# Optimization experiments

Measured on AMD Instinct MI355X. Metric: run time of the kernel, lower is better.

## Reference

```python
"""Two layers of a hybrid diffusion / flow-matching backbone over latent tokens.

Each layer (weights shared between the context prefix and the latent tokens):
  1. macaron half-step SwiGLU FFN (residual weight 1/2), adaLN-modulated
  2. parallel head-group token mixing from ONE combined input projection:
       - 12 heads of 2-D neighbourhood attention (min(8,ROWS) x 16 clamped window,
         learned per-head 2-D relative position bias, QK-norm); latent queries see
         their window keys plus all context keys in one softmax; context queries
         see all context keys
       - 4 channel groups of FNet Fourier mixing (real part of the 2-D DFT over
         (positions, group channels)), followed by a per-group linear map
     outputs concatenated over head groups into ONE output projection
  3. macaron half-step SwiGLU FFN (residual weight 1/2), adaLN-modulated
Latent tokens are modulated by c, context tokens by the learned vector c_ctx.

Inputs:  x (BATCH, SEQ, D_MODEL), c (BATCH, D_MODEL), ctx (BATCH, CTX_LEN, D_MODEL),
         c_ctx (D_MODEL,), per-layer weights stacked on a leading DEPTH axis.
Output:  latent stream (BATCH, SEQ, D_MODEL).
"""
import jax, jax.numpy as jnp
from jax import lax

D_MODEL = 2048
BATCH = 4
SEQ = 2048
DEPTH = 2

CTX_LEN = 256
GRID_W = 64
HEAD_DIM = 128
D_MIX = D_MODEL
N_NA_HEADS = 12
NA_WIDTH = N_NA_HEADS * HEAD_DIM
N_FOUR_GROUPS = 4
FOUR_DIM = 128
FOUR_WIDTH = N_FOUR_GROUPS * FOUR_DIM
IN_WIDTH = 3 * NA_WIDTH + FOUR_WIDTH
WIN_ROWS = 8
WIN_COLS = 16
D_FF = 5632
N_MOD = 9
EPS = 1e-6


def _rms(x, w):
    xf = x.astype(jnp.float32)
    y = xf * lax.rsqrt(jnp.mean(xf * xf, axis=-1, keepdims=True) + EPS)
    return (y * w.astype(jnp.float32)).astype(x.dtype)


def _modulate(xn, shift, scale):
    return xn * (1 + scale) + shift


def _swiglu(h, wi, wo):
    g, u = jnp.split(h @ wi, 2, axis=-1)
    return (jax.nn.silu(g) * u) @ wo


def _heads(t, gain=None):
    B, L, _ = t.shape
    t = t.reshape(B, L, N_NA_HEADS, HEAD_DIM)
    return t if gain is None else _rms(t, gain)


def _fourier(f, w_four):
    B, L, _ = f.shape
    fg = f.reshape(B, L, N_FOUR_GROUPS, FOUR_DIM).transpose(0, 2, 1, 3).astype(jnp.float32)
    mixed = jnp.fft.fft2(fg, axes=(-2, -1), norm="ortho").real.astype(f.dtype)
    out = jnp.einsum('bglc,gcd->blgd', mixed, w_four)
    return out.reshape(B, L, FOUR_WIDTH)


def _ctx_attn(qc, kc, vc):
    B, L, H, Dh = qc.shape
    s = jnp.einsum('bqhd,bkhd->bhqk', qc, kc).astype(jnp.float32) * (Dh ** -0.5)
    p = jax.nn.softmax(s, axis=-1).astype(vc.dtype)
    return jnp.einsum('bhqk,bkhd->bqhd', p, vc).reshape(B, L, H * Dh)


def _na_latent(q, k, v, kc, vc, rpb, rows):
    B, N, H, Dh = q.shape
    kh = min(WIN_ROWS, rows)
    kw = WIN_COLS

    def grid(t):
        return t.reshape(B, rows, GRID_W, H, Dh).transpose(0, 3, 1, 2, 4)

    qg, kg, vg = grid(q), grid(k), grid(v)
    r = jnp.arange(rows)
    row_start = jnp.clip(r - kh // 2, 0, rows - kh)
    row_idx = row_start[:, None] + jnp.arange(kh)
    k_rows = jnp.take(kg, row_idx, axis=2)
    v_rows = jnp.take(vg, row_idx, axis=2)

    col = jnp.arange(GRID_W)
    col_start = jnp.clip(col - kw // 2, 0, GRID_W - kw)
    col_in = (col[None, :] >= col_start[:, None]) & (col[None, :] < col_start[:, None] + kw)
    dr = row_idx - r[:, None] + (WIN_ROWS - 1)
    dc = jnp.clip(col[None, :] - col[:, None], -(kw - 1), kw - 1) + (WIN_COLS - 1)
    bias = rpb[:, dr[:, None, :, None], dc[None, :, None, :]]

    scale = Dh ** -0.5
    s_win = jnp.einsum('bhrqd,bhrikd->bhrqik', qg, k_rows).astype(jnp.float32) * scale \
        + bias.astype(jnp.float32)
    s_win = jnp.where(col_in[:, None, :], s_win, -jnp.inf)
    s_ctx = jnp.einsum('bhrqd,bchd->bhrqc', qg, kc).astype(jnp.float32) * scale
    s = jnp.concatenate([s_win.reshape(B, H, rows, GRID_W, kh * GRID_W), s_ctx], axis=-1)
    p = jax.nn.softmax(s, axis=-1).astype(v.dtype)
    p_win = p[..., :kh * GRID_W].reshape(B, H, rows, GRID_W, kh, GRID_W)
    p_ctx = p[..., kh * GRID_W:]
    o = jnp.einsum('bhrqik,bhrikd->bhrqd', p_win, v_rows) \
        + jnp.einsum('bhrqc,bchd->bhrqd', p_ctx, vc)
    return o.transpose(0, 2, 3, 1, 4).reshape(B, N, H * Dh)


def setup_inputs(seed: int = 0) -> dict:
    key = jax.random.key(seed)
    ks = jax.random.split(key, 17)

    def nrm(k, shape, s):
        return jax.random.normal(k, shape, jnp.float32) * s

    return {
        "x": nrm(ks[0], (BATCH, SEQ, D_MODEL), 1.0),
        "c": nrm(ks[1], (BATCH, D_MODEL), 1.0),
        "ctx": nrm(ks[2], (BATCH, CTX_LEN, D_MODEL), 1.0),
        "c_ctx": nrm(ks[3], (D_MODEL,), 1.0),
        "w_mod": nrm(ks[4], (DEPTH, D_MODEL, N_MOD * D_MODEL), 0.5 * D_MODEL ** -0.5),
        "b_mod": nrm(ks[5], (DEPTH, N_MOD * D_MODEL), 0.02),
        "norm_w": 1.0 + nrm(ks[6], (DEPTH, 3, D_MODEL), 0.1),
        "ffn1_wi": nrm(ks[7], (DEPTH, D_MODEL, 2 * D_FF), D_MODEL ** -0.5),
        "ffn1_wo": nrm(ks[8], (DEPTH, D_FF, D_MODEL), D_FF ** -0.5),
        "w_in": nrm(ks[9], (DEPTH, D_MODEL, IN_WIDTH), D_MODEL ** -0.5),
        "q_norm_w": 1.0 + nrm(ks[10], (DEPTH, HEAD_DIM), 0.1),
        "k_norm_w": 1.0 + nrm(ks[11], (DEPTH, HEAD_DIM), 0.1),
        "rpb": nrm(ks[12], (DEPTH, N_NA_HEADS, 2 * WIN_ROWS - 1, 2 * WIN_COLS - 1), 0.5),
        "w_four": nrm(ks[13], (DEPTH, N_FOUR_GROUPS, FOUR_DIM, FOUR_DIM), FOUR_DIM ** -0.5),
        "w_out": nrm(ks[14], (DEPTH, D_MIX, D_MODEL), D_MIX ** -0.5),
        "ffn2_wi": nrm(ks[15], (DEPTH, D_MODEL, 2 * D_FF), D_MODEL ** -0.5),
        "ffn2_wo": nrm(ks[16], (DEPTH, D_FF, D_MODEL), D_FF ** -0.5),
    }


def reference(x, c, ctx, c_ctx, w_mod, b_mod, norm_w, ffn1_wi, ffn1_wo, w_in,
              q_norm_w, k_norm_w, rpb, w_four, w_out, ffn2_wi, ffn2_wo):
    B, N, D = x.shape
    rows = N // GRID_W
    xc = ctx
    for l in range(DEPTH):
        last = l == DEPTH - 1
        m = [t[:, None, :] for t in jnp.split(jax.nn.silu(c) @ w_mod[l] + b_mod[l], N_MOD, axis=-1)]
        mc = jnp.split(jax.nn.silu(c_ctx) @ w_mod[l] + b_mod[l], N_MOD, axis=-1)

        x = x + 0.5 * m[2] * _swiglu(_modulate(_rms(x, norm_w[l, 0]), m[0], m[1]), ffn1_wi[l], ffn1_wo[l])
        xc = xc + 0.5 * mc[2] * _swiglu(_modulate(_rms(xc, norm_w[l, 0]), mc[0], mc[1]), ffn1_wi[l], ffn1_wo[l])

        h = _modulate(_rms(x, norm_w[l, 1]), m[3], m[4]) @ w_in[l]
        q, k, v, f = jnp.split(h, [NA_WIDTH, 2 * NA_WIDTH, 3 * NA_WIDTH], axis=-1)
        hcn = _modulate(_rms(xc, norm_w[l, 1]), mc[3], mc[4])
        if last:
            kc, vc = jnp.split(hcn @ w_in[l][:, NA_WIDTH:3 * NA_WIDTH], 2, axis=-1)
        else:
            qc, kc, vc, fc = jnp.split(hcn @ w_in[l], [NA_WIDTH, 2 * NA_WIDTH, 3 * NA_WIDTH], axis=-1)
        kc_h = _heads(kc, k_norm_w[l])
        vc_h = _heads(vc)

        na = _na_latent(_heads(q, q_norm_w[l]), _heads(k, k_norm_w[l]), _heads(v), kc_h, vc_h, rpb[l], rows)
        y = jnp.concatenate([na, _fourier(f, w_four[l])], axis=-1) @ w_out[l]
        x = x + m[5] * y

        if not last:
            nac = _ctx_attn(_heads(qc, q_norm_w[l]), kc_h, vc_h)
            yc = jnp.concatenate([nac, _fourier(fc, w_four[l])], axis=-1) @ w_out[l]
            xc = xc + mc[5] * yc
            xc = xc + 0.5 * mc[8] * _swiglu(_modulate(_rms(xc, norm_w[l, 2]), mc[6], mc[7]), ffn2_wi[l], ffn2_wo[l])

        x = x + 0.5 * m[8] * _swiglu(_modulate(_rms(x, norm_w[l, 2]), m[6], m[7]), ffn2_wi[l], ffn2_wo[l])
    return x
```

## Files before the change

kernel.hip:

```cpp
#include <hip/hip_runtime.h>
#include <hip/hip_cooperative_groups.h>
#include <cstdio>
namespace cg = cooperative_groups;

#define LAS __attribute__((address_space(3)))
typedef unsigned short bf16_t;
typedef short bf16x8 __attribute__((ext_vector_type(8)));
typedef float f32x4 __attribute__((ext_vector_type(4)));
typedef float f32x2 __attribute__((ext_vector_type(2)));
typedef unsigned u32x4 __attribute__((ext_vector_type(4)));
typedef unsigned u32x2 __attribute__((ext_vector_type(2)));

#ifndef MULTI_LAUNCH
#define MULTI_LAUNCH 0
#endif
#ifndef REP_PH
#define REP_PH (-1)
#endif
#ifndef REP_N
#define REP_N 0
#endif

constexpr int D = 2048, TL = 8192, TC = 1024, T = TL + TC, FF = 5632, NMODC = 9 * 2048;
constexpr int NTHR = 512;
constexpr int LDS_BYTES = 131072;
constexpr float LOG2E = 1.4426950408889634f;

constexpr size_t SZ_MOD = (size_t)2 * 5 * NMODC * 4;
constexpr size_t OFF_MOD = 0;
constexpr size_t OFF_WCS = OFF_MOD + SZ_MOD;
constexpr size_t OFF_X = OFF_WCS + (size_t)2 * 4 * 2 * 128 * 128 * 4;
constexpr size_t OFF_A = OFF_X + (size_t)T * D * 4;
constexpr size_t OFF_H = OFF_A + (size_t)T * D * 2;
constexpr size_t OFF_QK = OFF_H + (size_t)T * FF * 2;
constexpr size_t OFF_VTL = OFF_QK + (size_t)T * 3072 * 2;
constexpr size_t OFF_VTC = OFF_VTL + (size_t)4 * 1536 * 2048 * 2;
constexpr size_t OFF_UTL = OFF_VTC + (size_t)4 * 1536 * 256 * 2;
constexpr size_t OFF_UTC = OFF_UTL + (size_t)2048 * 4096 * 2;
constexpr size_t OFF_CAT = OFF_UTC + (size_t)2048 * 512 * 2;
constexpr size_t OFF_DFTL = OFF_CAT + (size_t)T * D * 2;
constexpr size_t OFF_DFTC = OFF_DFTL + (size_t)2048 * 4096 * 2;
constexpr size_t OFF_W = OFF_DFTC + (size_t)256 * 512 * 2;
constexpr size_t WSZ_WI = (size_t)2 * FF * D * 2, WSZ_WO = (size_t)D * FF * 2, WSZ_QK = (size_t)3072 * D * 2, WSZ_VF = (size_t)2560 * D * 2, WSZ_OUT = (size_t)D * D * 2;
constexpr size_t WO_WI1 = 0, WO_WO1 = WO_WI1 + WSZ_WI, WO_QK = WO_WO1 + WSZ_WO, WO_VF = WO_QK + WSZ_QK, WO_OUT = WO_VF + WSZ_VF, WO_WI2 = WO_OUT + WSZ_OUT, WO_WO2 = WO_WI2 + WSZ_WI;
constexpr size_t WSZ_LAYER = WO_WO2 + WSZ_WO;
constexpr size_t OFF_PART = OFF_W + 2 * WSZ_LAYER;
constexpr size_t OFF_DUMMY = OFF_PART + (size_t)8 * 32 * 65536 * 4;
constexpr size_t WS_END = OFF_DUMMY + (size_t)T * D * 4;

struct Params {
    const float* x; const float* c; const float* ctx; const float* c_ctx; const float* w_mod; const float* b_mod; const float* norm_w;
    const float* ffn1_wi; const float* ffn1_wo; const float* w_in; const float* q_norm_w; const float* k_norm_w; const float* rpb; const float* w_four;
    const float* w_out; const float* ffn2_wi; const float* ffn2_wo;
    float* out; unsigned char* ws; int ph_lo, ph_hi;
};

typedef const __attribute__((address_space(4))) Params* PP;

__device__ __forceinline__ unsigned pk_bf16(float lo, float hi) { unsigned r; asm("v_cvt_pk_bf16_f32 %0, %1, %2" : "=v"(r) : "v"(lo), "v"(hi)); return r; }
__device__ __forceinline__ float bf_lo(unsigned u) { return __uint_as_float(u << 16); }
__device__ __forceinline__ float bf_hi(unsigned u) { return __uint_as_float(u & 0xffff0000u); }

namespace pg8 {
constexpr int BM = 256, BK = 64, HALF = 128, HTB = HALF * BK * 2, NXCD = 8, WGM = 8;
__device__ __forceinline__ int lds_byte(int r, int c) { const int st = (r >> 4) * 2 + (c >> 5), rr = r & 15, cc = c & 31, ob = rr * 64 + cc * 2; return st * 1024 + (ob ^ (((ob >> 9) & 1) << 5)); }
__device__ __forceinline__ void stage_rc(int b, int& R, int& C) { const int st = b / 1024, sb = b % 1024, swz = sb ^ (((sb >> 9) & 1) << 5); R = (st >> 1) * 16 + swz / 64; C = (st & 1) * 32 + (swz % 64) / 2; }
__device__ __forceinline__ int perm32(int rho) { const int n = rho >> 4, i = rho & 15; return 8 * (i >> 2) + 4 * n + (i & 3); }

struct Unit { const char* a; const char* b; int pm, pn, kind; };
__device__ __forceinline__ unsigned mkpk(int pm0, int nM, int pn0, int nN, int kind) { return (unsigned)pm0 | ((unsigned)nM << 6) | ((unsigned)pn0 << 12) | ((unsigned)nN << 18) | ((unsigned)kind << 24); }
struct MSched {
    const bf16_t* A0; const bf16_t* B0; const bf16_t* A1; const bf16_t* B1; const bf16_t* A2; const bf16_t* B2; const bf16_t* A3; const bf16_t* B3;
    unsigned pk0, pk1, pk2, pk3; int st1, st2, st3; int total, G, c; size_t tstep; size_t koff;
    __device__ __forceinline__ bool next(int i, Unit& u) const {
        const int L = i * G + c; if (L >= total) return false;
        const bf16_t* sA = A0; const bf16_t* sB = B0; unsigned spk = pk0; int sst = 0;
        if (L >= st1) { sA = A1; sB = B1; spk = pk1; sst = st1; }
        asm volatile("" : "+s"(sA), "+s"(sB), "+s"(spk), "+s"(sst));
        if (L >= st2) { sA = A2; sB = B2; spk = pk2; sst = st2; }
        asm volatile("" : "+s"(sA), "+s"(sB), "+s"(spk), "+s"(sst));
        if (L >= st3) { sA = A3; sB = B3; spk = pk3; sst = st3; }
        asm volatile("" : "+s"(sA), "+s"(sB), "+s"(spk), "+s"(sst));
// ... 332 lines not shown
        i -= 704;
        if (i < 576) { transpose_unit(lds, tid, p->w_in + (size_t)l * D * 5120, 5120, D, i % 32, (i / 32 + i % 32) % 18, wl + WO_QK / 2, wl + WO_VF / 2, 2); continue; }
        i -= 576;
        if (i < 256) { transpose_unit(lds, tid, p->w_out + (size_t)l * D * D, D, D, i % 32, (i / 32 + i % 32) % 8, wl + WO_OUT / 2, nullptr, 0); continue; }
        i -= 256;
        if (i < 1408) { transpose_unit(lds, tid, p->ffn2_wi + (size_t)l * D * 2 * FF, 2 * FF, D, i % 32, (i / 32 + i % 32) % 44, wl + WO_WI2 / 2, nullptr, 1); continue; }
        i -= 1408;
        transpose_unit(lds, tid, p->ffn2_wo + (size_t)l * FF * D, D, FF, i % 88, (i / 88 + i % 88) % 8, wl + WO_WO2 / 2, nullptr, 0);
    }
}

constexpr size_t PPLANE = (size_t)32 * 65536;
__device__ __forceinline__ void norm_phase(const int tid, const int bx, unsigned char* ws, const float* xlat, const float* xctx, int nrows, const float* nw, const float* modl, int jshift,
                                           float* Xout, const float* P, const float* pgate, float pgs) {
    const int wave = tid >> 6, lane = tid & 63;
    bf16_t* A = (bf16_t*)(ws + OFF_A);
    for (int row = bx * 8 + wave; row < nrows; row += gridDim.x * 8) {
        const float* src = (row < TL ? xlat : xctx) + (size_t)row * D;
        const int b = row < TL ? (row >> 11) : 4;
        f32x4 v[8]; float ss = 0.f;
#pragma unroll
        for (int i = 0; i < 8; ++i) v[i] = *(const f32x4*)(src + 4 * (lane + 64 * i));
        if (P && row >= TL) {
            const int rr = row - TL; const float* pp = P + (size_t)((rr >> 8) * 8) * 65536 + (rr & 255) * 256 + 4 * lane;
#pragma unroll
            for (int i = 0; i < 8; ++i) { f32x4 a = (f32x4){0.f, 0.f, 0.f, 0.f};
#pragma unroll
                for (int ks = 0; ks < 8; ++ks) a += *(const f32x4*)(pp + (size_t)ks * PPLANE + (size_t)i * 65536);
                v[i] += a * (*(const f32x4*)(pgate + 4 * (lane + 64 * i)) * pgs); }
        }
        if (Xout && (P == nullptr || row >= TL)) {
#pragma unroll
            for (int i = 0; i < 8; ++i) *(f32x4*)(Xout + (size_t)row * D + 4 * (lane + 64 * i)) = v[i];
        }
#pragma unroll
        for (int i = 0; i < 8; ++i) ss += v[i][0] * v[i][0] + v[i][1] * v[i][1] + v[i][2] * v[i][2] + v[i][3] * v[i][3];
#pragma unroll
        for (int o = 32; o >= 1; o >>= 1) ss += __shfl_xor(ss, o);
        const float rstd = rsqrtf(ss * (1.0f / 2048.0f) + 1e-6f);
        const float* sh = modl + (size_t)b * NMODC + jshift * 2048; const float* scp = sh + 2048;
#pragma unroll
        for (int i = 0; i < 8; ++i) { const int col = 4 * (lane + 64 * i);
            const f32x4 w = *(const f32x4*)(nw + col), s1 = *(const f32x4*)(scp + col), s0 = *(const f32x4*)(sh + col);
            const f32x4 y = (v[i] * rstd * w) * (s1 + 1.0f) + s0;
            *(u32x2*)(A + (size_t)row * D + col) = (u32x2){pk_bf16(y[0], y[1]), pk_bf16(y[2], y[3])}; }
    }
}

typedef __bf16 bf2_t __attribute__((ext_vector_type(2)));
__device__ __forceinline__ float sumsq8(const u32x4& w, float s) {
#pragma unroll
    for (int i = 0; i < 4; ++i) { const float a = bf_lo(w[i]), b = bf_hi(w[i]); s = fmaf(a, a, s); s = fmaf(b, b, s); } return s; }

struct AttnK { u32x4 k0[4], k1[4]; float bias[8]; };
__device__ __forceinline__ void attn_load_k(AttnK& ch, const bf16_t* QK, const float* rpbh, int c, int nwin, int b, int h, int r, int rs, int s0, int cq, int fr, int fq) {
    const bool win = c < nwin; const int kr = rs + c;
    const int ktok0 = win ? (b * 2048 + kr * 64 + s0) : (TL + b * 256 + 32 * (c - nwin));
    const int krow = 8 * (fr >> 2) + (fr & 3);
    const u32x4* kp0 = (const u32x4*)(QK + (size_t)(ktok0 + krow) * 3072 + 1536 + h * 128 + 8 * fq);
    const u32x4* kp1 = (const u32x4*)((const bf16_t*)kp0 + 4 * 3072);
#pragma unroll
    for (int ks = 0; ks < 4; ++ks) { ch.k0[ks] = kp0[4 * ks]; ch.k1[ks] = kp1[4 * ks]; }
    if (win) {
        const float* rrow = rpbh + (kr - r + 7) * 31;
#pragma unroll
        for (int e = 0; e < 8; ++e) { const int ck = s0 + 8 * fq + e; ch.bias[e] = rrow[min(max(ck - cq, -15), 15) + 15]; }
    }
}
__device__ __forceinline__ void attn_load_v(u32x4 (&v)[8], const bf16_t* VtL, const bf16_t* VtC, int c, int nwin, int b, int h, int rs, int s0, int fr, int fq) {
    const bool win = c < nwin; const int kr = rs + c;
    const bf16_t* vbase = win ? (VtL + (size_t)(b * 1536 + h * 128) * 2048 + kr * 64 + s0) : (VtC + (size_t)(b * 1536 + h * 128) * 256 + 32 * (c - nwin));
    const int vpitch = win ? 2048 : 256;
    const bf16_t* vp = vbase + (size_t)fr * vpitch + 8 * fq;
#pragma unroll
    for (int dt = 0; dt < 8; ++dt) v[dt] = *(const u32x4*)(vp + (size_t)(16 * dt) * vpitch);
}

__device__ __forceinline__ void attn_item(const bf16_t* QK, const bf16_t* VtL, const bf16_t* VtC, bf16_t* CAT, const float* gq, const float* gk, const float* rpbh,
                                          int b, int h, int r, int qt, bool ctxq, int lane) {
    const int fr = lane & 15, fq = lane >> 4;
    const int qtok = ctxq ? (TL + b * 256 + qt * 16 + fr) : (b * 2048 + r * 64 + qt * 16 + fr);
    bf16x8 qf[4];
    {
        const u32x4* qp = (const u32x4*)(QK + (size_t)qtok * 3072 + h * 128 + 8 * fq);
        u32x4 qr[4]; float ss = 0.f;
#pragma unroll
        for (int ks = 0; ks < 4; ++ks) { qr[ks] = qp[4 * ks]; ss = sumsq8(qr[ks], ss); }
        ss += __shfl_xor(ss, 16); ss += __shfl_xor(ss, 32);
        const float rq = rsqrtf(ss * (1.0f / 128.0f) + 1e-6f) * (0.08838834764831845f * LOG2E);
#pragma unroll
        for (int ks = 0; ks < 4; ++ks) { const int d0 = 32 * ks + 8 * fq;
            const f32x4 ga = *(const f32x4*)(gq + d0) * *(const f32x4*)(gk + d0), gb = *(const f32x4*)(gq + d0 + 4) * *(const f32x4*)(gk + d0 + 4);
            u32x4 w; w.x = pk_bf16(bf_lo(qr[ks].x) * rq * ga[0], bf_hi(qr[ks].x) * rq * ga[1]); w.y = pk_bf16(bf_lo(qr[ks].y) * rq * ga[2], bf_hi(qr[ks].y) * rq * ga[3]);
            w.z = pk_bf16(bf_lo(qr[ks].z) * rq * gb[0], bf_hi(qr[ks].z) * rq * gb[1]); w.w = pk_bf16(bf_lo(qr[ks].w) * rq * gb[2], bf_hi(qr[ks].w) * rq * gb[3]);
            qf[ks] = __builtin_bit_cast(bf16x8, w); }
    }
    const int nwin = ctxq ? 0 : 8, nch = nwin + 8;
    const int rs = min(max(r - 4, 0), 24);
    const int s0 = (qt == 0) ? 0 : (qt == 1) ? 8 : (qt == 2) ? 24 : 32;
    const int cq = 16 * qt + fr, cs = min(max(cq - 8, 0), 48);
    const int lo = cs - (s0 + 8 * fq);
    unsigned vmask = (lo >= 0) ? (0xFFFFu << min(lo, 31)) : (0xFFFFu >> min(-lo, 31));
    asm volatile("" : "+v"(vmask));
    float m_run = -INFINITY, l_run = 0.f;
    f32x4 O[8];
#pragma unroll
    for (int dt = 0; dt < 8; ++dt) O[dt] = (f32x4){0.f, 0.f, 0.f, 0.f};
    AttnK cur, nxt; u32x4 vv[8];
    attn_load_k(cur, QK, rpbh, 0, nwin, b, h, r, rs, s0, cq, fr, fq);
    for (int c = 0; c < nch; ++c) {
        const bool win = c < nwin;
        attn_load_v(vv, VtL, VtC, c, nwin, b, h, rs, s0, fr, fq);
        attn_load_k(nxt, QK, rpbh, (c + 1 < nch) ? c + 1 : c, nwin, b, h, r, rs, s0, cq, fr, fq);
        float ss0 = 0.f, ss1 = 0.f;
#pragma unroll
        for (int ks = 0; ks < 4; ++ks) { ss0 = sumsq8(cur.k0[ks], ss0); ss1 = sumsq8(cur.k1[ks], ss1); }
        ss0 += __shfl_xor(ss0, 16); ss0 += __shfl_xor(ss0, 32); ss1 += __shfl_xor(ss1, 16); ss1 += __shfl_xor(ss1, 32);
        const float rk0 = rsqrtf(ss0 * (1.0f / 128.0f) + 1e-6f), rk1 = rsqrtf(ss1 * (1.0f / 128.0f) + 1e-6f);
        f32x4 sa = (f32x4){0.f, 0.f, 0.f, 0.f}, sb = (f32x4){0.f, 0.f, 0.f, 0.f};
#pragma unroll
        for (int ks = 0; ks < 4; ++ks) { sa = __builtin_amdgcn_mfma_f32_16x16x32_bf16(__builtin_bit_cast(bf16x8, cur.k0[ks]), qf[ks], sa, 0, 0, 0);
            sb = __builtin_amdgcn_mfma_f32_16x16x32_bf16(__builtin_bit_cast(bf16x8, cur.k1[ks]), qf[ks], sb, 0, 0, 0); }
        float s[8];
#pragma unroll
        for (int t = 0; t < 4; ++t) { s[t] = sa[t] * __shfl(rk0, 4 * fq + t); s[4 + t] = sb[t] * __shfl(rk1, 4 * fq + t); }
        if (win) {
#pragma unroll
            for (int e = 0; e < 8; ++e) s[e] = ((vmask >> e) & 1u) ? s[e] + cur.bias[e] * LOG2E : -INFINITY;
        }
        float cm = fmaxf(fmaxf(fmaxf(s[0], s[1]), fmaxf(s[2], s[3])), fmaxf(fmaxf(s[4], s[5]), fmaxf(s[6], s[7])));
        cm = fmaxf(cm, __shfl_xor(cm, 16)); cm = fmaxf(cm, __shfl_xor(cm, 32));
        const float mn = fmaxf(m_run, cm), alpha = __builtin_amdgcn_exp2f(m_run - mn);
        float ps = 0.f;
#pragma unroll
        for (int e = 0; e < 8; ++e) { s[e] = __builtin_amdgcn_exp2f(s[e] - mn); ps += s[e]; }
        l_run = l_run * alpha + ps; m_run = mn;
        const u32x4 pw = (u32x4){pk_bf16(s[0], s[1]), pk_bf16(s[2], s[3]), pk_bf16(s[4], s[5]), pk_bf16(s[6], s[7])};
        const bf16x8 pf = __builtin_bit_cast(bf16x8, pw);
#pragma unroll
        for (int dt = 0; dt < 8; ++dt) { O[dt] *= alpha; O[dt] = __builtin_amdgcn_mfma_f32_16x16x32_bf16(__builtin_bit_cast(bf16x8, vv[dt]), pf, O[dt], 0, 0, 0); }
        cur = nxt;
    }
    l_run += __shfl_xor(l_run, 16); l_run += __shfl_xor(l_run, 32);
    const float inv = 1.0f / l_run;
    bf16_t* op = CAT + (size_t)qtok * D + h * 128 + 4 * fq;
#pragma unroll
    for (int dt = 0; dt < 8; ++dt) *(u32x2*)(op + 16 * dt) = (u32x2){pk_bf16(O[dt][0] * inv, O[dt][1] * inv), pk_bf16(O[dt][2] * inv, O[dt][3] * inv)};
}

__global__ void __launch_bounds__(NTHR, 2) fwd_megakernel(Params p_unused) {
    extern __shared__ __attribute__((aligned(16))) unsigned char lds_raw[];
    LAS unsigned char* lds = (LAS unsigned char*)lds_raw;
    cg::grid_group grid = cg::this_grid();
    const int G = gridDim.x;
    const int ph_lo = p_unused.ph_lo, ph_hi = p_unused.ph_hi;
    for (int ph = ph_lo; ph < ph_hi; ++ph)
    for (int rep = 0; rep < ((ph == REP_PH) ? 1 + REP_N : 1); ++rep) {
        if (ph > ph_lo || rep > 0) grid.sync();
        PP p = (PP)__builtin_amdgcn_kernarg_segment_ptr(); asm volatile("" : "+s"(p));
        int tid = threadIdx.x, bx = blockIdx.x; unsigned char* ws = p->ws;
        asm volatile("" : "+v"(tid)); asm volatile("" : "+s"(bx)); asm volatile("" : "+s"(ws));
        const int wave = tid >> 6, lane = tid & 63;
    float* X = (float*)(ws + OFF_X); bf16_t* A = (bf16_t*)(ws + OFF_A); bf16_t* H = (bf16_t*)(ws + OFF_H); bf16_t* QK = (bf16_t*)(ws + OFF_QK);
    bf16_t* VtL = (bf16_t*)(ws + OFF_VTL); bf16_t* VtC = (bf16_t*)(ws + OFF_VTC); bf16_t* UtL = (bf16_t*)(ws + OFF_UTL); bf16_t* UtC = (bf16_t*)(ws + OFF_UTC);
    bf16_t* CAT = (bf16_t*)(ws + OFF_CAT); const bf16_t* DFTL = (const bf16_t*)(ws + OFF_DFTL); const bf16_t* DFTC = (const bf16_t*)(ws + OFF_DFTC);
    const float* MOD = (const float*)(ws + OFF_MOD);

        if (ph == 0) { prep_phase(lds, tid, bx, p, rep); continue; }
        const int l = (ph - 1) / 10, sp = (ph - 1) % 10; const bool last = (l == 1);
        const float* modl = MOD + (size_t)l * 5 * NMODC;
        const unsigned char* wl = ws + OFF_W + (size_t)l * WSZ_LAYER;
        if (sp == 0 || sp == 3 || sp == 7) {
            if (ph == 1) for (int it = bx; it < 256; it += G) fold_unit(lds, tid, p, it);
            const bool first = (ph == 1);
            const int nrows = (last && sp == 7) ? TL : T;
            const bool pend = !first && !(last && sp == 7);
            const float* pgate = (sp == 0) ? MOD + 4 * NMODC + 8 * 2048 : modl + 4 * NMODC + (sp == 3 ? 2 : 5) * 2048;
            norm_phase(tid, bx, ws, first ? p->x : X, first ? p->ctx - (size_t)TL * D : X, nrows, p->norm_w + (size_t)(l * 3 + (sp == 0 ? 0 : sp == 3 ? 1 : 2)) * D, modl, sp == 0 ? 0 : sp == 3 ? 3 : 6,
                       (first || pend) ? X : nullptr, pend ? (const float*)(ws + OFF_PART) : nullptr, pgate, sp == 7 ? 1.0f : 0.5f);
        } else if (sp == 1 || sp == 8) {
            const int nM = (last && sp == 8) ? 32 : 36;
            const pg8::MSched S = pg8::sched1(A, (const bf16_t*)(wl + (sp == 1 ? WO_WI1 : WO_WI2)), nM, 44, 0, G, bx, (size_t)256 * D * 2);
            pg8::EpiSwiglu E{H};
            pg8::gemm_phase(lds, tid, D, D, S, E);
        } else if (sp == 2 || sp == 9 || sp == 6) {
            const bool fin = last && sp == 9; const bool hasctx = !(last && sp != 2);
            const bf16_t* Am = (sp == 6) ? CAT : H; const int K = (sp == 6) ? D : FF;
            const bf16_t* Bm = (const bf16_t*)(wl + (sp == 2 ? WO_WO1 : sp == 9 ? WO_WO2 : WO_OUT));
            float* dummy = (float*)(ws + OFF_DUMMY);
            {
                const pg8::MSched S = pg8::sched1(Am, Bm, 32, 8, 0, G, bx, (size_t)256 * K * 2);
                pg8::EpiRes E{X, rep ? dummy : fin ? p->out : X, rep ? dummy : X, modl + (sp == 2 ? 2 : sp == 6 ? 5 : 8) * 2048, sp == 6 ? 1.0f : 0.5f, nullptr};
                pg8::gemm_phase(lds, tid, K, K, S, E);
            }
            if (hasctx) {
                for (int su = bx; su < 256; su += G) {
                    const int ks = su & 7, tile = su >> 3;
                    const int np = (sp == 6) ? 2 : (ks < 4 ? 6 : 5), p0 = (sp == 6) ? 2 * ks : (ks < 4 ? 6 * ks : 24 + 5 * (ks - 4));
                    pg8::MSched S = pg8::sched1(Am, Bm, 36, 8, 0, 1 << 20, 0, (size_t)256 * K * 2);
                    S.pk0 = S.pk1 = S.pk2 = S.pk3 = pg8::mkpk(32 + (tile >> 3), 1, tile & 7, 1, 0); S.total = 1; S.koff = (size_t)p0 * 256;
                    pg8::EpiRes E{X, dummy, dummy, modl, 0.f, (float*)(ws + OFF_PART) + (size_t)ks * PPLANE};
                    pg8::gemm_phase(lds, tid, np * 128, K, S, E);
                }
            }
        } else if (sp == 4) {
            const bf16_t* Wqk = (const bf16_t*)(wl + WO_QK); const bf16_t* Wvf = (const bf16_t*)(wl + WO_VF);
            pg8::MSched S; S.G = G; S.c = bx; S.tstep = (size_t)256 * D * 2; S.koff = 0;
            S.A0 = A; S.B0 = Wqk; S.A1 = Wvf; S.B1 = A; S.A2 = A; S.B2 = Wqk; S.A3 = Wvf; S.B3 = A;
            S.pk0 = pg8::mkpk(0, last ? 32 : 36, 0, 12, 0); S.pk1 = pg8::mkpk(0, 10, 0, last ? 32 : 36, 1); S.pk2 = pg8::mkpk(32, 4, 6, 6, 0); S.pk3 = pg8::mkpk(0, 6, 32, 4, 1);
            S.st1 = last ? 384 : 432; S.st2 = last ? 704 : 0x7fffffff; S.st3 = last ? 728 : 0x7fffffff; S.total = last ? 752 : 792;
            pg8::EpiWin E{ws};
            pg8::gemm_phase(lds, tid, D, D, S, E);
        } else {
            const int ndft = last ? 64 : 72;
            if (bx < ndft) {
                const bool dl = bx < 64; const int K = dl ? 4096 : 512;
                const pg8::MSched S = pg8::sched1(dl ? DFTL : DFTC, dl ? UtL : UtC, dl ? 8 : 1, 8, dl ? 0 : 1, dl ? 64 : 8, dl ? bx : bx - 64, (size_t)256 * K * 2);
                pg8::EpiDft E{CAT};
                pg8::gemm_phase(lds, tid, K, K, S, E);
            } else {
                const int nitems = last ? 6144 : 6144 + 768;
                const float* gq = p->q_norm_w + l * 128; const float* gk = p->k_norm_w + l * 128;
                for (int it = (bx - ndft) * 8 + wave; it < nitems; it += (G - ndft) * 8) {
                    if (it < 6144) { const int qt = it & 3, h = (it >> 2) % 12, rb = it / 48, r = rb & 31, b = rb >> 5;
                        attn_item(QK, VtL, VtC, CAT, gq, gk, p->rpb + (size_t)(l * 12 + h) * 15 * 31, b, h, r, qt, false, lane); }
                    else { const int j = it - 6144, qt = j & 15, h = (j >> 4) % 12, b = j / 192;
                        attn_item(QK, VtL, VtC, CAT, gq, gk, p->rpb, b, h, 0, qt, true, lane); }
                }
            }
        }
    }
}

extern "C" void kernel_launch(void* const* d_in, const int* in_sizes, int n_in, void* d_out, int out_size, void* d_ws, size_t ws_size, hipStream_t stream) {
    static int grid_blocks = 0;
    if (!grid_blocks) {
        int dev = 0, cus = 0, per_cu = 0;
        hipGetDevice(&dev);
        hipDeviceGetAttribute(&cus, hipDeviceAttributeMultiprocessorCount, dev);
        hipFuncSetAttribute((const void*)fwd_megakernel, hipFuncAttributeMaxDynamicSharedMemorySize, LDS_BYTES);
        hipOccupancyMaxActiveBlocksPerMultiprocessor(&per_cu, (const void*)fwd_megakernel, NTHR, LDS_BYTES);
        if (per_cu < 1) { fprintf(stderr, "occupancy query says %d blocks/CU\n", per_cu); per_cu = 1; }
        grid_blocks = cus * 1;
        if (ws_size < WS_END) fprintf(stderr, "workspace too small: %zu < %zu\n", ws_size, (size_t)WS_END);
    }
    Params p{};
    p.x = (const float*)d_in[0]; p.c = (const float*)d_in[1]; p.ctx = (const float*)d_in[2]; p.c_ctx = (const float*)d_in[3]; p.w_mod = (const float*)d_in[4]; p.b_mod = (const float*)d_in[5];
    p.norm_w = (const float*)d_in[6]; p.ffn1_wi = (const float*)d_in[7]; p.ffn1_wo = (const float*)d_in[8]; p.w_in = (const float*)d_in[9]; p.q_norm_w = (const float*)d_in[10];
    p.k_norm_w = (const float*)d_in[11]; p.rpb = (const float*)d_in[12]; p.w_four = (const float*)d_in[13]; p.w_out = (const float*)d_in[14]; p.ffn2_wi = (const float*)d_in[15]; p.ffn2_wo = (const float*)d_in[16];
    p.out = (float*)d_out; p.ws = (unsigned char*)d_ws;
    hipMemsetAsync((char*)d_ws + OFF_MOD, 0, SZ_MOD, stream);
#if MULTI_LAUNCH
    for (int ph = 0; ph < 21; ++ph) { p.ph_lo = ph; p.ph_hi = ph + 1; hipLaunchKernelGGL(fwd_megakernel, dim3(grid_blocks), dim3(NTHR), LDS_BYTES, stream, p); }
#else
    p.ph_lo = 0; p.ph_hi = 21;
    void* args[] = {&p};
    hipError_t e = hipLaunchCooperativeKernel((const void*)fwd_megakernel, dim3(grid_blocks), dim3(NTHR), args, LDS_BYTES, stream);
    if (e != hipSuccess) fprintf(stderr, "cooperative launch failed: %s (grid %d)\n", hipGetErrorString(e), grid_blocks);
#endif
}
```

Baseline: 4.364 ms.

## Stage attention K/V tiles in LDS per block and add hierarchical XCD barrier

Rewrites neighbourhood attention so each 512-thread block handles a head pair and full query row, staging K, V, per-key rsqrt norms and scaled position bias in LDS with register prefetch of the next chunk. All waves then share these tiles instead of each wave reloading K/V from global memory. It also replaces grid.sync with a custom two-level (per-XCD then global) atomic barrier with timeout spin caps. Repetition macros for profiling are added at value 1. The change brings extra __syncthreads per chunk and relies on the correctness of the hand-written barrier.

```diff
diff --git a/kernel.hip b/kernel.hip
--- a/kernel.hip
+++ b/kernel.hip
@@ -20,14 +20,21 @@
 #ifndef REP_N
 #define REP_N 0
 #endif
+#define ATT_REP 1
+#define DFT_REP 1
+#define SYNC_REP 1
+#define NORM_REP 1
 
 constexpr int D = 2048, TL = 8192, TC = 1024, T = TL + TC, FF = 5632, NMODC = 9 * 2048;
 constexpr int NTHR = 512;
-constexpr int LDS_BYTES = 131072;
+constexpr int LDS_STAGE = 131072;
+constexpr int LDS_BYTES = LDS_STAGE + 64;
 constexpr float LOG2E = 1.4426950408889634f;
 
 constexpr size_t SZ_MOD = (size_t)2 * 5 * NMODC * 4;
-constexpr size_t OFF_MOD = 0;
+constexpr size_t OFF_BAR = 0;
+constexpr size_t SZ_BAR = 16384;
+constexpr size_t OFF_MOD = OFF_BAR + SZ_BAR;
 constexpr size_t OFF_WCS = OFF_MOD + SZ_MOD;
 constexpr size_t OFF_X = OFF_WCS + (size_t)2 * 4 * 2 * 128 * 128 * 4;
 constexpr size_t OFF_A = OFF_X + (size_t)T * D * 4;
@@ -466,34 +473,41 @@
 #pragma unroll
     for (int i = 0; i < 4; ++i) { const float a = bf_lo(w[i]), b = bf_hi(w[i]); s = fmaf(a, a, s); s = fmaf(b, b, s); } return s; }
 
-struct AttnK { u32x4 k0[4], k1[4]; float bias[8]; };
-__device__ __forceinline__ void attn_load_k(AttnK& ch, const bf16_t* QK, const float* rpbh, int c, int nwin, int b, int h, int r, int rs, int s0, int cq, int fr, int fq) {
-    const bool win = c < nwin; const int kr = rs + c;
-    const int ktok0 = win ? (b * 2048 + kr * 64 + s0) : (TL + b * 256 + 32 * (c - nwin));
-    const int krow = 8 * (fr >> 2) + (fr & 3);
-    const u32x4* kp0 = (const u32x4*)(QK + (size_t)(ktok0 + krow) * 3072 + 1536 + h * 128 + 8 * fq);
-    const u32x4* kp1 = (const u32x4*)((const bf16_t*)kp0 + 4 * 3072);
-#pragma unroll
-    for (int ks = 0; ks < 4; ++ks) { ch.k0[ks] = kp0[4 * ks]; ch.k1[ks] = kp1[4 * ks]; }
-    if (win) {
-        const float* rrow = rpbh + (kr - r + 7) * 31;
-#pragma unroll
-        for (int e = 0; e < 8; ++e) { const int ck = s0 + 8 * fq + e; ch.bias[e] = rrow[min(max(ck - cq, -15), 15) + 15]; }
-    }
-}
-__device__ __forceinline__ void attn_load_v(u32x4 (&v)[8], const bf16_t* VtL, const bf16_t* VtC, int c, int nwin, int b, int h, int rs, int s0, int fr, int fq) {
-    const bool win = c < nwin; const int kr = rs + c;
-    const bf16_t* vbase = win ? (VtL + (size_t)(b * 1536 + h * 128) * 2048 + kr * 64 + s0) : (VtC + (size_t)(b * 1536 + h * 128) * 256 + 32 * (c - nwin));
+constexpr int AT_KP = 272, AT_VP = 144;
+constexpr int AT_K = 0, AT_V = AT_K + 2 * 64 * AT_KP, AT_RK = AT_V + 2 * 128 * AT_VP, AT_BIAS = AT_RK + 512, AT_END = AT_BIAS + 2 * 480 * 4;
+struct AtStage { u32x4 k[4], v[4]; };
+__device__ __forceinline__ void at_load(AtStage& st, const bf16_t* QK, const bf16_t* VtL, const bf16_t* VtC, int c, int nwin, int b, int hp, int rs, int tid) {
+    const int hs = hp * 2 + (tid >> 8), t8 = tid & 255;
+    const bool win = c < nwin;
+    const int ktok0 = win ? (b * 2048 + (rs + c) * 64) : (TL + b * 256 + 64 * (c - nwin));
+    const bf16_t* kp = QK + (size_t)(ktok0 + (t8 >> 4)) * 3072 + 1536 + hs * 128 + 8 * (t8 & 15);
+#pragma unroll
+    for (int j = 0; j < 4; ++j) st.k[j] = *(const u32x4*)(kp + (size_t)(16 * j) * 3072);
+    const bf16_t* vsrc = win ? (VtL + (size_t)(b * 1536 + hs * 128) * 2048 + (rs + c) * 64) : (VtC + (size_t)(b * 1536 + hs * 128) * 256 + 64 * (c - nwin));
     const int vpitch = win ? 2048 : 256;
-    const bf16_t* vp = vbase + (size_t)fr * vpitch + 8 * fq;
-#pragma unroll
-    for (int dt = 0; dt < 8; ++dt) v[dt] = *(const u32x4*)(vp + (size_t)(16 * dt) * vpitch);
-}
-
-__device__ __forceinline__ void attn_item(const bf16_t* QK, const bf16_t* VtL, const bf16_t* VtC, bf16_t* CAT, const float* gq, const float* gk, const float* rpbh,
-                                          int b, int h, int r, int qt, bool ctxq, int lane) {
-    const int fr = lane & 15, fq = lane >> 4;
-    const int qtok = ctxq ? (TL + b * 256 + qt * 16 + fr) : (b * 2048 + r * 64 + qt * 16 + fr);
+    const bf16_t* vp = vsrc + (size_t)(t8 >> 3) * vpitch + 8 * (t8 & 7);
+#pragma unroll
+    for (int j = 0; j < 4; ++j) st.v[j] = *(const u32x4*)(vp + (size_t)(32 * j) * vpitch);
+}
+__device__ __forceinline__ void at_store(const AtStage& st, LAS unsigned char* lds, int tid) {
+    const int sh = tid >> 8, t8 = tid & 255;
+#pragma unroll
+    for (int j = 0; j < 4; ++j) { const int row = (t8 >> 4) + 16 * j;
+        float ss = sumsq8(st.k[j], 0.f); ss += __shfl_xor(ss, 1); ss += __shfl_xor(ss, 2); ss += __shfl_xor(ss, 4); ss += __shfl_xor(ss, 8);
+        if ((t8 & 15) == 0) *(LAS float*)(lds + AT_RK + (sh * 64 + row) * 4) = rsqrtf(ss * (1.0f / 128.0f) + 1e-6f);
+        *(LAS u32x4*)(lds + AT_K + (sh * 64 + row) * AT_KP + 16 * (t8 & 15)) = st.k[j]; }
+#pragma unroll
+    for (int j = 0; j < 4; ++j) *(LAS u32x4*)(lds + AT_V + (sh * 128 + (t8 >> 3) + 32 * j) * AT_VP + 16 * (t8 & 7)) = st.v[j];
+}
+
+__device__ __forceinline__ void attn_block(LAS unsigned char* lds, const int tid, const bf16_t* QK, const bf16_t* VtL, const bf16_t* VtC, bf16_t* CAT, const float* gq, const float* gk, const float* rpbl,
+                                           int b, int hp, int r, int qg, bool ctxq) {
+    const int lane = tid & 63, wave = tid >> 6, fr = lane & 15, fq = lane >> 4, hh = wave >> 2, qt = wave & 3, h = hp * 2 + hh;
+    const int qtok = ctxq ? (TL + b * 256 + qg * 64 + qt * 16 + fr) : (b * 2048 + r * 64 + qt * 16 + fr);
+    const int nwin = ctxq ? 0 : 8, nchunks = nwin + 4;
+    const int rs = min(max(r - 4, 0), 24);
+    AtStage st;
+    at_load(st, QK, VtL, VtC, 0, nwin, b, hp, rs, tid);
     bf16x8 qf[4];
     {
         const u32x4* qp = (const u32x4*)(QK + (size_t)qtok * 3072 + h * 128 + 8 * fq);
@@ -509,8 +523,10 @@
             w.z = pk_bf16(bf_lo(qr[ks].z) * rq * gb[0], bf_hi(qr[ks].z) * rq * gb[1]); w.w = pk_bf16(bf_lo(qr[ks].w) * rq * gb[2], bf_hi(qr[ks].w) * rq * gb[3]);
             qf[ks] = __builtin_bit_cast(bf16x8, w); }
     }
-    const int nwin = ctxq ? 0 : 8, nch = nwin + 8;
-    const int rs = min(max(r - 4, 0), 24);
+    __syncthreads();
+    if (!ctxq) for (int e = tid; e < 2 * 465; e += NTHR) { const int sh = e >= 465, i = e - sh * 465; *(LAS float*)(lds + AT_BIAS + (sh * 480 + i) * 4) = rpbl[(size_t)(hp * 2 + sh) * 465 + i] * LOG2E; }
+    at_store(st, lds, tid);
+    __syncthreads();
     const int s0 = (qt == 0) ? 0 : (qt == 1) ? 8 : (qt == 2) ? 24 : 32;
     const int cq = 16 * qt + fr, cs = min(max(cq - 8, 0), 48);
     const int lo = cs - (s0 + 8 * fq);
@@ -520,46 +536,113 @@
     f32x4 O[8];
 #pragma unroll
     for (int dt = 0; dt < 8; ++dt) O[dt] = (f32x4){0.f, 0.f, 0.f, 0.f};
-    AttnK cur, nxt; u32x4 vv[8];
-    attn_load_k(cur, QK, rpbh, 0, nwin, b, h, r, rs, s0, cq, fr, fq);
-    for (int c = 0; c < nch; ++c) {
+    const int krow = 8 * (fr >> 2) + (fr & 3);
+    for (int c = 0; c < nchunks; ++c) {
         const bool win = c < nwin;
-        attn_load_v(vv, VtL, VtC, c, nwin, b, h, rs, s0, fr, fq);
-        attn_load_k(nxt, QK, rpbh, (c + 1 < nch) ? c + 1 : c, nwin, b, h, r, rs, s0, cq, fr, fq);
-        float ss0 = 0.f, ss1 = 0.f;
-#pragma unroll
-        for (int ks = 0; ks < 4; ++ks) { ss0 = sumsq8(cur.k0[ks], ss0); ss1 = sumsq8(cur.k1[ks], ss1); }
-        ss0 += __shfl_xor(ss0, 16); ss0 += __shfl_xor(ss0, 32); ss1 += __shfl_xor(ss1, 16); ss1 += __shfl_xor(ss1, 32);
-        const float rk0 = rsqrtf(ss0 * (1.0f / 128.0f) + 1e-6f), rk1 = rsqrtf(ss1 * (1.0f / 128.0f) + 1e-6f);
-        f32x4 sa = (f32x4){0.f, 0.f, 0.f, 0.f}, sb = (f32x4){0.f, 0.f, 0.f, 0.f};
-#pragma unroll
-        for (int ks = 0; ks < 4; ++ks) { sa = __builtin_amdgcn_mfma_f32_16x16x32_bf16(__builtin_bit_cast(bf16x8, cur.k0[ks]), qf[ks], sa, 0, 0, 0);
-            sb = __builtin_amdgcn_mfma_f32_16x16x32_bf16(__builtin_bit_cast(bf16x8, cur.k1[ks]), qf[ks], sb, 0, 0, 0); }
-        float s[8];
-#pragma unroll
-        for (int t = 0; t < 4; ++t) { s[t] = sa[t] * __shfl(rk0, 4 * fq + t); s[4 + t] = sb[t] * __shfl(rk1, 4 * fq + t); }
-        if (win) {
-#pragma unroll
-            for (int e = 0; e < 8; ++e) s[e] = ((vmask >> e) & 1u) ? s[e] + cur.bias[e] * LOG2E : -INFINITY;
+        if (c + 1 < nchunks) at_load(st, QK, VtL, VtC, c + 1, nwin, b, hp, rs, tid);
+        const int nsub = win ? 1 : 2;
+        for (int sub = 0; sub < nsub; ++sub) {
+            const int koff = win ? s0 : 32 * sub;
+            const LAS unsigned char* kl = lds + AT_K + (hh * 64 + koff + krow) * AT_KP + 16 * fq;
+            u32x4 k0[4], k1[4], vv[8];
+#pragma unroll
+            for (int ks = 0; ks < 4; ++ks) { k0[ks] = *(const LAS u32x4*)(kl + 64 * ks); k1[ks] = *(const LAS u32x4*)(kl + 4 * AT_KP + 64 * ks); }
+            const f32x4 rka = *(const LAS f32x4*)(lds + AT_RK + (hh * 64 + koff + 8 * fq) * 4), rkb = *(const LAS f32x4*)(lds + AT_RK + (hh * 64 + koff + 8 * fq + 4) * 4);
+            const LAS unsigned char* vl = lds + AT_V + (hh * 128 + fr) * AT_VP + (koff + 8 * fq) * 2;
+#pragma unroll
+            for (int dt = 0; dt < 8; ++dt) vv[dt] = *(const LAS u32x4*)(vl + 16 * dt * AT_VP);
+            f32x4 sa = (f32x4){0.f, 0.f, 0.f, 0.f}, sb = (f32x4){0.f, 0.f, 0.f, 0.f};
+#pragma unroll
+            for (int ks = 0; ks < 4; ++ks) { sa = __builtin_amdgcn_mfma_f32_16x16x32_bf16(__builtin_bit_cast(bf16x8, k0[ks]), qf[ks], sa, 0, 0, 0);
+                sb = __builtin_amdgcn_mfma_f32_16x16x32_bf16(__builtin_bit_cast(bf16x8, k1[ks]), qf[ks], sb, 0, 0, 0); }
+            float s[8];
+#pragma unroll
+            for (int t = 0; t < 4; ++t) { s[t] = sa[t] * rka[t]; s[4 + t] = sb[t] * rkb[t]; }
+            if (win) {
+                const LAS float* brow = (const LAS float*)(lds + AT_BIAS) + hh * 480 + (rs + c - r + 7) * 31 + 15 + (s0 + 8 * fq - cq);
+#pragma unroll
+                for (int e = 0; e < 8; ++e) { const int dcl = min(max(s0 + 8 * fq + e - cq, -15), 15) - (s0 + 8 * fq - cq); s[e] = ((vmask >> e) & 1u) ? s[e] + brow[dcl] : -INFINITY; }
+            }
+            float cm = fmaxf(fmaxf(fmaxf(s[0], s[1]), fmaxf(s[2], s[3])), fmaxf(fmaxf(s[4], s[5]), fmaxf(s[6], s[7])));
+            cm = fmaxf(cm, __shfl_xor(cm, 16)); cm = fmaxf(cm, __shfl_xor(cm, 32));
+            const float mn = fmaxf(m_run, cm), alpha = __builtin_amdgcn_exp2f(m_run - mn);
+            float ps = 0.f;
+#pragma unroll
+            for (int e = 0; e < 8; ++e) { s[e] = __builtin_amdgcn_exp2f(s[e] - mn); ps += s[e]; }
+            l_run = l_run * alpha + ps; m_run = mn;
+            const u32x4 pw = (u32x4){pk_bf16(s[0], s[1]), pk_bf16(s[2], s[3]), pk_bf16(s[4], s[5]), pk_bf16(s[6], s[7])};
+            const bf16x8 pf = __builtin_bit_cast(bf16x8, pw);
+#pragma unroll
+            for (int dt = 0; dt < 8; ++dt) { O[dt] *= alpha; O[dt] = __builtin_amdgcn_mfma_f32_16x16x32_bf16(__builtin_bit_cast(bf16x8, vv[dt]), pf, O[dt], 0, 0, 0); }
         }
-        float cm = fmaxf(fmaxf(fmaxf(s[0], s[1]), fmaxf(s[2], s[3])), fmaxf(fmaxf(s[4], s[5]), fmaxf(s[6], s[7])));
-        cm = fmaxf(cm, __shfl_xor(cm, 16)); cm = fmaxf(cm, __shfl_xor(cm, 32));
-        const float mn = fmaxf(m_run, cm), alpha = __builtin_amdgcn_exp2f(m_run - mn);
-        float ps = 0.f;
-#pragma unroll
-        for (int e = 0; e < 8; ++e) { s[e] = __builtin_amdgcn_exp2f(s[e] - mn); ps += s[e]; }
-        l_run = l_run * alpha + ps; m_run = mn;
-        const u32x4 pw = (u32x4){pk_bf16(s[0], s[1]), pk_bf16(s[2], s[3]), pk_bf16(s[4], s[5]), pk_bf16(s[6], s[7])};
-        const bf16x8 pf = __builtin_bit_cast(bf16x8, pw);
-#pragma unroll
-        for (int dt = 0; dt < 8; ++dt) { O[dt] *= alpha; O[dt] = __builtin_amdgcn_mfma_f32_16x16x32_bf16(__builtin_bit_cast(bf16x8, vv[dt]), pf, O[dt], 0, 0, 0); }
-        cur = nxt;
+        if (c + 1 < nchunks) { __syncthreads(); at_store(st, lds, tid); __syncthreads(); }
     }
     l_run += __shfl_xor(l_run, 16); l_run += __shfl_xor(l_run, 32);
     const float inv = 1.0f / l_run;
     bf16_t* op = CAT + (size_t)qtok * D + h * 128 + 4 * fq;
 #pragma unroll
     for (int dt = 0; dt < 8; ++dt) *(u32x2*)(op + 16 * dt) = (u32x2){pk_bf16(O[dt][0] * inv, O[dt][1] * inv), pk_bf16(O[dt][2] * inv, O[dt][3] * inv)};
+}
+
+#define XB_TMO      128
+#define XB_XCNT(j)  (256  + 64 * (j))
+#define XB_XSUB(j)  (1280 + 64 * (j))
+#define XB_XGEN(j)  (2304 + 64 * (j))
+#define XB_TOP      3328
+#define XB_TOPGEN   3392
+#define XCD_BAR_WORDS 3456
+#define XB_SPIN_CAP (1u << 20)
+__device__ __forceinline__ unsigned xb_ld(unsigned* p)              { return __hip_atomic_load(p, __ATOMIC_RELAXED, __HIP_MEMORY_SCOPE_AGENT); }
+__device__ __forceinline__ unsigned xb_add(unsigned* p, unsigned v) { return __hip_atomic_fetch_add(p, v, __ATOMIC_RELAXED, __HIP_MEMORY_SCOPE_AGENT); }
+__device__ __forceinline__ unsigned xb_xcc_id() { return (unsigned)__builtin_amdgcn_s_getreg((3 << 11) | 20) & 0xFu; }
+#define XB_SPIN(cond, bar) do { unsigned _sp = 0; while (cond) { __builtin_amdgcn_s_sleep(1); \
+    if ((++_sp & 255u) == 0u) { if (xb_ld(&(bar)[XB_TMO])) break; if (_sp > XB_SPIN_CAP) { atomicAdd(&(bar)[XB_TMO], 1u); break; } } } } while (0)
+struct XcdBarrier { unsigned* bar; unsigned x; volatile LAS unsigned* st; };
+__device__ __forceinline__ XcdBarrier xcd_barrier_post(unsigned* bar, volatile LAS unsigned* st) {
+    XcdBarrier b; b.bar = bar; b.x = xb_xcc_id(); b.st = st;
+    if (threadIdx.x == 0) (void)xb_add(&bar[XB_XCNT(b.x)], 1u);
+    return b;
+}
+__device__ __forceinline__ void xcd_barrier_complete(unsigned* bar, unsigned x, unsigned& nloc, unsigned& nx) {
+    const unsigned G = gridDim.x * gridDim.y * gridDim.z;
+    unsigned sum, cnt, mine, sp = 0u;
+    for (;;) {
+        sum = 0u; cnt = 0u; mine = 0u;
+#pragma unroll
+        for (unsigned j = 0; j < 16; ++j) { const unsigned c = xb_ld(&bar[XB_XCNT(j)]); sum += c; cnt += (c > 0u) ? 1u : 0u; mine = (j == x) ? c : mine; }
+        if (sum == G) break;
+        __builtin_amdgcn_s_sleep(1);
+        if ((++sp & 255u) == 0u) { if (xb_ld(&bar[XB_TMO])) break; if (sp > XB_SPIN_CAP) { atomicAdd(&bar[XB_TMO], 1u); break; } }
+    }
+    nloc = mine > 0u ? mine : 1u; nx = cnt > 0u ? cnt : 1u;
+}
+__device__ __forceinline__ void xcd_barrier(const XcdBarrier& b) {
+    asm volatile("s_waitcnt vmcnt(0)" ::: "memory");
+    __syncthreads();
+    if (threadIdx.x == 0) {
+        unsigned* bar = b.bar;
+        __builtin_amdgcn_s_waitcnt(0);
+        unsigned nloc = b.st[0], nx = b.st[1];
+        if (nloc == 0u) { xcd_barrier_complete(bar, b.x, nloc, nx); b.st[0] = nloc; b.st[1] = nx; }
+        const unsigned old = xb_add(&bar[XB_XSUB(b.x)], 1u);
+        const unsigned gen = old / nloc;
+        if (old + 1u == (gen + 1u) * nloc) {
+            __builtin_amdgcn_fence(__ATOMIC_RELEASE, "agent");
+            asm volatile("s_waitcnt vmcnt(0)" ::: "memory");
+            const unsigned og = xb_add(&bar[XB_TOP], 1u);
+            const unsigned tg = og / nx;
+            if (og + 1u == (tg + 1u) * nx) xb_add(&bar[XB_TOPGEN], 1u);
+            else XB_SPIN(xb_ld(&bar[XB_TOPGEN]) == tg, bar);
+            __builtin_amdgcn_fence(__ATOMIC_ACQUIRE, "agent");
+            xb_add(&bar[XB_XGEN(b.x)], 1u);
+            asm volatile("s_waitcnt vmcnt(0)" ::: "memory");
+        } else {
+            XB_SPIN(xb_ld(&bar[XB_XGEN(b.x)]) == gen, bar);
+            __builtin_amdgcn_fence(__ATOMIC_ACQUIRE, "agent");
+            asm volatile("s_waitcnt vmcnt(0)" ::: "memory");
+        }
+    }
+    __syncthreads();
 }
 
 __global__ void __launch_bounds__(NTHR, 2) fwd_megakernel(Params p_unused) {
@@ -568,9 +651,12 @@
     cg::grid_group grid = cg::this_grid();
     const int G = gridDim.x;
     const int ph_lo = p_unused.ph_lo, ph_hi = p_unused.ph_hi;
+    if (threadIdx.x < 16) ((LAS unsigned*)(lds + LDS_STAGE))[threadIdx.x] = 0u;
+    __syncthreads();
+    const XcdBarrier xbar = xcd_barrier_post((unsigned*)(p_unused.ws + OFF_BAR), (volatile LAS unsigned*)(lds + LDS_STAGE));
     for (int ph = ph_lo; ph < ph_hi; ++ph)
     for (int rep = 0; rep < ((ph == REP_PH) ? 1 + REP_N : 1); ++rep) {
-        if (ph > ph_lo || rep > 0) grid.sync();
+        if (ph > ph_lo || rep > 0) for (int sr = 0; sr < SYNC_REP; ++sr) { if (ph == 1 && rep == 0 && sr == 0) grid.sync(); else xcd_barrier(xbar); }
         PP p = (PP)__builtin_amdgcn_kernarg_segment_ptr(); asm volatile("" : "+s"(p));
         int tid = threadIdx.x, bx = blockIdx.x; unsigned char* ws = p->ws;
         asm volatile("" : "+v"(tid)); asm volatile("" : "+s"(bx)); asm volatile("" : "+s"(ws));
@@ -590,8 +676,9 @@
             const int nrows = (last && sp == 7) ? TL : T;
             const bool pend = !first && !(last && sp == 7);
             const float* pgate = (sp == 0) ? MOD + 4 * NMODC + 8 * 2048 : modl + 4 * NMODC + (sp == 3 ? 2 : 5) * 2048;
+            for (int nrep = 0; nrep < NORM_REP; ++nrep)
             norm_phase(tid, bx, ws, first ? p->x : X, first ? p->ctx - (size_t)TL * D : X, nrows, p->norm_w + (size_t)(l * 3 + (sp == 0 ? 0 : sp == 3 ? 1 : 2)) * D, modl, sp == 0 ? 0 : sp == 3 ? 3 : 6,
-                       (first || pend) ? X : nullptr, pend ? (const float*)(ws + OFF_PART) : nullptr, pgate, sp == 7 ? 1.0f : 0.5f);
+                       (nrep == 0 && (first || pend)) ? X : nullptr, (nrep == 0 && pend) ? (const float*)(ws + OFF_PART) : nullptr, pgate, sp == 7 ? 1.0f : 0.5f);
         } else if (sp == 1 || sp == 8) {
             const int nM = (last && sp == 8) ? 32 : 36;
             const pg8::MSched S = pg8::sched1(A, (const bf16_t*)(wl + (sp == 1 ? WO_WI1 : WO_WI2)), nM, 44, 0, G, bx, (size_t)256 * D * 2);
@@ -626,20 +713,22 @@
             pg8::EpiWin E{ws};
             pg8::gemm_phase(lds, tid, D, D, S, E);
         } else {
-            const int ndft = last ? 64 : 72;
-            if (bx < ndft) {
+            for (int drep = 0; drep < DFT_REP; ++drep)
+            if (bx < 64 || (!last && bx < 72)) {
                 const bool dl = bx < 64; const int K = dl ? 4096 : 512;
                 const pg8::MSched S = pg8::sched1(dl ? DFTL : DFTC, dl ? UtL : UtC, dl ? 8 : 1, 8, dl ? 0 : 1, dl ? 64 : 8, dl ? bx : bx - 64, (size_t)256 * K * 2);
                 pg8::EpiDft E{CAT};
+#ifndef NO_G4
                 pg8::gemm_phase(lds, tid, K, K, S, E);
-            } else {
-                const int nitems = last ? 6144 : 6144 + 768;
-                const float* gq = p->q_norm_w + l * 128; const float* gk = p->k_norm_w + l * 128;
-                for (int it = (bx - ndft) * 8 + wave; it < nitems; it += (G - ndft) * 8) {
-                    if (it < 6144) { const int qt = it & 3, h = (it >> 2) % 12, rb = it / 48, r = rb & 31, b = rb >> 5;
-                        attn_item(QK, VtL, VtC, CAT, gq, gk, p->rpb + (size_t)(l * 12 + h) * 15 * 31, b, h, r, qt, false, lane); }
-                    else { const int j = it - 6144, qt = j & 15, h = (j >> 4) % 12, b = j / 192;
-                        attn_item(QK, VtL, VtC, CAT, gq, gk, p->rpb, b, h, 0, qt, true, lane); }
+#endif
+            }
+            for (int arep = 0; arep < ATT_REP; ++arep)
+            if (bx >= 64) {
+                const int nitems = last ? 768 : 768 + 96;
+                const float* gq = p->q_norm_w + l * 128; const float* gk = p->k_norm_w + l * 128; const float* rpbl = p->rpb + (size_t)l * 12 * 465;
+                for (int it = bx - 64; it < nitems; it += G - 64) {
+                    if (it < 768) { const int hp = it % 6, rb = it / 6; attn_block(lds, tid, QK, VtL, VtC, CAT, gq, gk, rpbl, rb >> 5, hp, rb & 31, 0, false); }
+                    else { const int j = it - 768, hp = j % 6, qg = (j / 6) & 3, b = j / 24; attn_block(lds, tid, QK, VtL, VtC, CAT, gq, gk, rpbl, b, hp, 0, qg, true); }
                 }
             }
         }
@@ -663,7 +752,7 @@
     p.norm_w = (const float*)d_in[6]; p.ffn1_wi = (const float*)d_in[7]; p.ffn1_wo = (const float*)d_in[8]; p.w_in = (const float*)d_in[9]; p.q_norm_w = (const float*)d_in[10];
     p.k_norm_w = (const float*)d_in[11]; p.rpb = (const float*)d_in[12]; p.w_four = (const float*)d_in[13]; p.w_out = (const float*)d_in[14]; p.ffn2_wi = (const float*)d_in[15]; p.ffn2_wo = (const float*)d_in[16];
     p.out = (float*)d_out; p.ws = (unsigned char*)d_ws;
-    hipMemsetAsync((char*)d_ws + OFF_MOD, 0, SZ_MOD, stream);
+    (void)hipMemsetAsync((char*)d_ws + OFF_BAR, 0, SZ_BAR + SZ_MOD, stream);
 #if MULTI_LAUNCH
     for (int ph = 0; ph < 21; ++ph) { p.ph_lo = ph; p.ph_hi = ph + 1; hipLaunchKernelGGL(fwd_megakernel, dim3(grid_blocks), dim3(NTHR), LDS_BYTES, stream, p); }
 #else
```

Result: faster. 3.854 ms (-11.7%).
